# Optimization experiments

Hardware: AMD Instinct MI355X
Metric: run time of the kernel (lower is better)

## Reference

```python
import math
import jax
import jax.numpy as jnp
from jax import lax

D_MODEL = 1024
BATCH = 4
SEQ = 4096
DEPTH = 4

CTX_LEN = 256
GRID_W = 64
EPS = 1e-6

A_HEADS = 4
A_QK = 128
A_V = 256
A_WIDTH = A_HEADS * A_V
A_CHUNK = 64
F_BIAS_LO = 3.0
F_BIAS_HI = 6.0

B_HEADS = 8
B_QK = 64
B_V = 128
B_WIDTH = B_HEADS * B_V
B_QBLOCK = 128
ROPE_AXIS_DIM = B_QK // 2
ROPE_THETA = 10000.0

C_GROUPS = 4
C_GROUP_DIM = 256
C_WIDTH = C_GROUPS * C_GROUP_DIM

N_BRANCH = 3

COL_SIZES = (
    A_HEADS * A_QK, A_HEADS * A_QK, A_WIDTH, 4 * A_HEADS, A_WIDTH, A_WIDTH,
    B_HEADS * 2 * B_QK, B_HEADS * 2 * B_QK, B_WIDTH, B_WIDTH,
    C_WIDTH, C_WIDTH,
    N_BRANCH * D_MODEL,
)
D_IN = 2 * A_HEADS * A_QK + 3 * A_WIDTH + 4 * A_HEADS + 4 * B_HEADS * B_QK + 2 * B_WIDTH + 2 * C_WIDTH + N_BRANCH * D_MODEL


def rmsnorm(x, w):
    xf = x.astype(jnp.float32)
    y = xf * lax.rsqrt(jnp.mean(xf * xf, axis=-1, keepdims=True) + EPS)
    return (y * w.astype(jnp.float32)).astype(x.dtype)


def split_cols(p):
    parts, start = [], 0
    for size in COL_SIZES:
        parts.append(p[..., start:start + size])
        start += size
    return parts


def axial_rope_tables(n_tokens):
    rows = n_tokens // GRID_W
    row = jnp.repeat(jnp.arange(rows, dtype=jnp.float32), GRID_W)
    col = jnp.tile(jnp.arange(GRID_W, dtype=jnp.float32), rows)
    inv_freq = ROPE_THETA ** (-jnp.arange(0, ROPE_AXIS_DIM, 2, dtype=jnp.float32) / ROPE_AXIS_DIM)
    ang_r = row[:, None] * inv_freq
    ang_c = col[:, None] * inv_freq
    ex = lambda t: t[:, None, None, :]
    return (ex(jnp.cos(ang_r)), ex(jnp.sin(ang_r)), ex(jnp.cos(ang_c)), ex(jnp.sin(ang_c)))


def _rotate(x, cos, sin):
    x1, x2 = jnp.split(x, 2, axis=-1)
    return jnp.concatenate([x1 * cos - x2 * sin, x2 * cos + x1 * sin], axis=-1)


def apply_axial_rope(x, rope):
    cos_r, sin_r, cos_c, sin_c = rope
    xr, xc = jnp.split(x.astype(jnp.float32), 2, axis=-1)
    return jnp.concatenate([_rotate(xr, cos_r, sin_r), _rotate(xc, cos_c, sin_c)], axis=-1).astype(x.dtype)


def mlstm_prep(q, k, v, g, b_if):
    bsz, n, _ = q.shape
    heads = lambda t, d: t.astype(jnp.float32).reshape(bsz, n, A_HEADS, d).transpose(0, 2, 1, 3)
    qh = heads(q, A_QK)
    kh = heads(k, A_QK) * (A_QK ** -0.5)
    vh = heads(v, A_V)
    pre = (g.astype(jnp.float32).reshape(bsz, n, 4, A_HEADS)
           + b_if.astype(jnp.float32).reshape(4, A_HEADS)).transpose(2, 0, 3, 1)
    fwd = (pre[0], jax.nn.log_sigmoid(pre[1]))
    bwd = (pre[2], jax.nn.log_sigmoid(pre[3]))
    return qh, kh, vh, (fwd, bwd)


def mlstm_zero_state(bsz):
    return (jnp.zeros((bsz, A_HEADS, A_QK, A_V), jnp.float32),
            jnp.zeros((bsz, A_HEADS, A_QK), jnp.float32),
            jnp.zeros((bsz, A_HEADS), jnp.float32))


def mlstm_scan(q, k, v, ig, lf, state):
    bsz, nh, n, _ = q.shape
    nc = n // A_CHUNK

    def chunks(t):
        return jnp.moveaxis(t.reshape(bsz, nh, nc, A_CHUNK, *t.shape[3:]), 2, 0)

    tril = jnp.tril(jnp.ones((A_CHUNK, A_CHUNK), dtype=bool))

    def body(carry, inp):
        c_st, n_st, m_st = carry
        qc, kc, vc, ic, fc = inp
        b = jnp.cumsum(fc, axis=-1)
        dmat = jnp.where(tril, b[..., :, None] - b[..., None, :] + ic[..., None, :], -jnp.inf)
        inter = b + m_st[..., None]
        m_row = jnp.maximum(jnp.max(dmat, axis=-1), inter)
        a = jnp.exp(dmat - m_row[..., None]) * jnp.einsum('bhtd,bhsd->bhts', qc, kc)
        w_inter = jnp.exp(inter - m_row)
        num = jnp.einsum('bhts,bhsv->bhtv', a, vc) + w_inter[..., None] * jnp.einsum('bhtd,bhdv->bhtv', qc, c_st)
        den = jnp.sum(a, axis=-1) + w_inter * jnp.einsum('bhtd,bhd->bht', qc, n_st)
        h = num / jnp.maximum(jnp.abs(den), jnp.exp(-m_row))[..., None]
        b_last = b[..., -1]
        g = b_last[..., None] - b + ic
        m_new = jnp.maximum(b_last + m_st, jnp.max(g, axis=-1))
        wk = jnp.exp(g - m_new[..., None])
        decay = jnp.exp(b_last + m_st - m_new)
        c_new = decay[..., None, None] * c_st + jnp.einsum('bhsd,bhsv->bhdv', kc * wk[..., None], vc)
        n_new = decay[..., None] * n_st + jnp.einsum('bhs,bhsd->bhd', wk, kc)
        return (c_new, n_new, m_new), h

    state, h = lax.scan(body, state, (chunks(q), chunks(k), chunks(v), chunks(ig), chunks(lf)))
    return jnp.moveaxis(h, 0, 2).reshape(bsz, nh, n, v.shape[-1]), state


def mlstm_direction(q, k, v, ig, lf, state, reverse):
    if reverse:
        h, state = mlstm_scan(jnp.flip(q, 2), jnp.flip(k, 2), jnp.flip(v, 2), jnp.flip(ig, 2), jnp.flip(lf, 2), state)
        return jnp.flip(h, 2), state
    return mlstm_scan(q, k, v, ig, lf, state)


def mlstm_mixer(q, k, v, gates, q_c, k_c, v_c, gates_c):
    h_lat, h_ctx = [], []
    for d, reverse in enumerate((False, True)):
        ig_c, lf_c = gates_c[d]
        ig, lf = gates[d]
        hc_d, st = mlstm_direction(q_c, k_c, v_c, ig_c, lf_c, mlstm_zero_state(q_c.shape[0]), reverse)
        h_d, _ = mlstm_direction(q, k, v, ig, lf, st, reverse)
        h_lat.append(h_d)
        h_ctx.append(hc_d)
    return h_lat[0] + h_lat[1], h_ctx[0] + h_ctx[1]


def mlstm_out(h, o, z, a_norm_w):
    bsz, _, n, _ = h.shape
    hn = rmsnorm(h.transpose(0, 2, 1, 3), a_norm_w.reshape(A_HEADS, A_V)).reshape(bsz, n, A_WIDTH)
    return hn.astype(o.dtype) * jax.nn.sigmoid(o) * jax.nn.silu(z)


def diffattn_prep(q, k, v, q_norm_w, k_norm_w, rope):
    bsz, n, _ = q.shape
    qh = rmsnorm(q.reshape(bsz, n, B_HEADS, 2, B_QK), q_norm_w)
    kh = rmsnorm(k.reshape(bsz, n, B_HEADS, 2, B_QK), k_norm_w)
    if rope is not None:
        qh = apply_axial_rope(qh, rope)
        kh = apply_axial_rope(kh, rope)
    vh = v.reshape(bsz, n, B_HEADS, B_V).transpose(0, 2, 1, 3)
    return qh.transpose(0, 2, 3, 1, 4), kh.transpose(0, 2, 3, 1, 4), vh


def attend(q, k, v, lam):
    s = jnp.einsum('bhmqd,bhmkd->bhmqk', q, k, preferred_element_type=jnp.float32) * (B_QK ** -0.5)
    p = jax.nn.softmax(s, axis=-1)
    w = p[:, :, 0] - lam * p[:, :, 1]
    return jnp.einsum('bhqk,bhkv->bhqv', w.astype(v.dtype), v)


def attend_blocked(q, k, v, lam):
    bsz, nh, nm, n, d = q.shape
    nb = n // B_QBLOCK
    qb = jnp.moveaxis(q.reshape(bsz, nh, nm, nb, B_QBLOCK, d), 3, 0)
    o = lax.map(lambda blk: attend(blk, k, v, lam), qb)
    return jnp.moveaxis(o, 0, 2).reshape(bsz, nh, n, v.shape[-1])


def diffattn_out(o, subln_w, lam_init):
    bsz, _, n, _ = o.shape
    return (rmsnorm(o, subln_w) * (1.0 - lam_init)).transpose(0, 2, 1, 3).reshape(bsz, n, B_WIDTH)


def fourier_mix(u):
    bsz, n, _ = u.shape
    uf = u.astype(jnp.float32).reshape(bsz, n, C_GROUPS, C_GROUP_DIM)
    y = jnp.fft.fft2(uf, axes=(1, 3), norm="ortho").real
    return y.reshape(bsz, n, C_WIDTH).astype(u.dtype)


def merge(y_a, y_b, y_c, mg, w_a_out, w_b_out, w_c_out, w_out):
    g_a, g_b, g_c = jnp.split(jax.nn.sigmoid(mg), N_BRANCH, axis=-1)
    y = g_a * (y_a @ w_a_out) + g_b * (y_b @ w_b_out) + g_c * (y_c @ w_c_out)
    return y @ w_out


def hybrid_layer(x, ctx, sc, sc_ctx, rope, layer_idx, last, norm_w, w_ada, b_ada, w_in, b_if, a_norm_w,
                 q_norm_w, k_norm_w, lambda_q1, lambda_k1, lambda_q2, lambda_k2, subln_w,
                 w_a_out, w_b_out, w_c_out, w_out):
    shift, scale, gate = jnp.split((sc @ w_ada + b_ada)[:, None, :], 3, axis=-1)
    shift_c, scale_c, gate_c = jnp.split(sc_ctx @ w_ada + b_ada, 3)
    h = rmsnorm(x, norm_w) * (1.0 + scale) + shift
    hc = rmsnorm(ctx, norm_w) * (1.0 + scale_c) + shift_c
    aq, ak, av, ag, ao, az, bq, bk, bv, bz, cu, cz, mg = split_cols(h @ w_in)
    aq_c, ak_c, av_c, ag_c, ao_c, az_c, bq_c, bk_c, bv_c, bz_c, cu_c, cz_c, mg_c = split_cols(hc @ w_in)

    qa, ka, va, ga = mlstm_prep(aq, ak, av, ag, b_if)
    qa_c, ka_c, va_c, ga_c = mlstm_prep(aq_c, ak_c, av_c, ag_c, b_if)
    h_a, h_a_c = mlstm_mixer(qa, ka, va, ga, qa_c, ka_c, va_c, ga_c)
    y_a = mlstm_out(h_a, ao, az, a_norm_w)

    lam_init = 0.8 - 0.6 * math.exp(-0.3 * layer_idx)
    f32 = jnp.float32
    lam = (jnp.exp(jnp.sum(lambda_q1.astype(f32) * lambda_k1.astype(f32)))
           - jnp.exp(jnp.sum(lambda_q2.astype(f32) * lambda_k2.astype(f32))) + lam_init)
    qb, kb, vb = diffattn_prep(bq, bk, bv, q_norm_w, k_norm_w, rope)
    qb_c, kb_c, vb_c = diffattn_prep(bq_c, bk_c, bv_c, q_norm_w, k_norm_w, None)
    o_b = attend_blocked(qb, jnp.concatenate([kb_c, kb], axis=3), jnp.concatenate([vb_c, vb], axis=2), lam)
    y_b = diffattn_out(o_b, subln_w, lam_init) * jax.nn.silu(bz)

    y_c = fourier_mix(cu) * jax.nn.silu(cz)

    x = x + gate * merge(y_a, y_b, y_c, mg, w_a_out, w_b_out, w_c_out, w_out)
    if not last:
        y_a_c = mlstm_out(h_a_c, ao_c, az_c, a_norm_w)
        y_b_c = diffattn_out(attend(qb_c, kb_c, vb_c, lam), subln_w, lam_init) * jax.nn.silu(bz_c)
        y_c_c = fourier_mix(cu_c) * jax.nn.silu(cz_c)
        ctx = ctx + gate_c * merge(y_a_c, y_b_c, y_c_c, mg_c, w_a_out, w_b_out, w_c_out, w_out)
    return x, ctx


def setup_inputs(seed: int = 0) -> dict:
    key = jax.random.key(seed)
    ks = jax.random.split(key, 24)
    f32 = jnp.float32
    nrm = lambda k, shape, s: jax.random.normal(k, shape, f32) * s
    f_base = jnp.linspace(F_BIAS_LO, F_BIAS_HI, A_HEADS, dtype=f32)
    zeros_h = jnp.zeros((A_HEADS,), f32)
    b_if = jnp.concatenate([zeros_h, f_base, zeros_h, f_base])[None, :] + nrm(ks[8], (DEPTH, 4 * A_HEADS), 0.1)
    return {
        "x": nrm(ks[0], (BATCH, SEQ, D_MODEL), 1.0),
        "c": nrm(ks[1], (BATCH, D_MODEL), 1.0),
        "ctx": nrm(ks[2], (BATCH, CTX_LEN, D_MODEL), 1.0),
        "c_ctx": nrm(ks[3], (D_MODEL,), 1.0),
        "norm_w": 1.0 + nrm(ks[4], (DEPTH, D_MODEL), 0.02),
        "w_ada": nrm(ks[5], (DEPTH, D_MODEL, 3 * D_MODEL), 0.5 * D_MODEL ** -0.5),
        "b_ada": nrm(ks[6], (DEPTH, 3 * D_MODEL), 0.02),
        "w_in": nrm(ks[7], (DEPTH, D_MODEL, D_IN), D_MODEL ** -0.5),
        "b_if": b_if,
        "a_norm_w": 1.0 + nrm(ks[9], (DEPTH, A_WIDTH), 0.02),
        "q_norm_w": 1.0 + nrm(ks[10], (DEPTH, B_QK), 0.02),
        "k_norm_w": 1.0 + nrm(ks[11], (DEPTH, B_QK), 0.02),
        "lambda_q1": nrm(ks[12], (DEPTH, B_QK), 0.1),
# ... rest of the reference not shown
```

## Files before the change

kernel.hip:

```cpp
#include <hip/hip_runtime.h>
#include <hip/hip_cooperative_groups.h>
#include <cstdio>
#include <cstdint>
namespace cg = cooperative_groups;

#define LAS __attribute__((address_space(3)))
typedef unsigned short bf16_t;
typedef short bf16x8 __attribute__((ext_vector_type(8)));
typedef float f32x4 __attribute__((ext_vector_type(4)));
typedef float f32x16 __attribute__((ext_vector_type(16)));
typedef unsigned u32x4 __attribute__((ext_vector_type(4)));
typedef unsigned u32x2 __attribute__((ext_vector_type(2)));

constexpr int NTHREADS = 512;
constexpr int LDS_BYTES = 144 * 1024;
constexpr int NB = 4, SEQ = 4096, CTXL = 256, TB = 4352, NTOK = NB * TB, DM = 1024, DIN = 13328, DEPTH = 4;
constexpr int NNAT = 11264, NTR = 2560;
constexpr float EPS = 1e-6f;
constexpr float LOG2E = 1.4426950408889634f;

constexpr size_t WS_CTL = 0;
constexpr size_t WS_MOD = 65536;
constexpr size_t WS_T2A = 311296;
constexpr size_t WS_T2B = 573440;
constexpr size_t WS_F2T = 835584;
constexpr size_t WS_G2T = 901120;
constexpr size_t WS_T1 = 1048576;
constexpr size_t WS_WNAT = 68157440;
constexpr size_t WS_WTR = 91226112;
constexpr size_t WS_WOUT = 96468992;
constexpr size_t WS_H = 104857600;
constexpr size_t WS_GATES = 140509184;
constexpr size_t WS_CTXS = 141623296;
constexpr size_t WS_AQ = 145817600;
constexpr size_t WS_AK = 163643392;
constexpr size_t WS_AKT = 181469184;
constexpr size_t WS_AVT = 199294976;
constexpr size_t WS_BVT = 234946560;
constexpr size_t WS_AO = 270598144;
constexpr size_t WS_AZ = 306249728;
// ... 225 lines not shown
                    for (int n = 0; n < 2; ++n) acc[a][b][m][n] = (f32x4){0.f, 0.f, 0.f, 0.f};
        cur = nxt; cA = nA; cB = nB; ++ui;
        if constexpr (ALIGN_EPI) { if (wr == 1) PG8_BAR; }
    }
    PG8_WAIT_V(0);
    if constexpr (!ALIGN_EPI) { if (wr == 0) PG8_BAR; }
    PG8_BAR;
#undef PG8_SA
#undef PG8_SB
#undef PG8_STAGE
#undef PG8_LDA
#undef PG8_LDB
#undef PG8_MMA
#undef PG8_WAIT_V
#undef PG8_WAIT_L
#undef PG8_BAR
#undef PG8_SCHED
}

__device__ __forceinline__ u32x4 pack8(const f32x4& v0, const f32x4& v1) {
    u32x4 o; o[0] = cvtpk(v0[0], v0[1]); o[1] = cvtpk(v0[2], v0[3]); o[2] = cvtpk(v1[0], v1[1]); o[3] = cvtpk(v1[2], v1[3]); return o;
}

struct SchedNat {
    static constexpr int BHALF_ROWS = 128; static __device__ __forceinline__ int bmap(int R) { return R; }
    const char* H; const char* W; int G, c;
    __device__ bool next(int i, Unit& u) const {
        if (!tile_order((long)i * G + c, NTOK / 256, NNAT / 256, u.pm, u.pn)) return false;
        u.a = H + (size_t)u.pm * 256 * 2048; u.b = W + (size_t)u.pn * 256 * 2048; u.aux = 0; return true;
    }
};
struct EpiNat {
    static constexpr bool PERM = true, CHAIN = false;
    unsigned char* ws;
    __device__ __forceinline__ void operator()(const f32x4 (&acc)[2][2][4][2], const Unit& u, int wr, int wc, int fr, int fq) const {
        const int colt = u.pn * 256;
        size_t base; int ld, c0; float scale = 1.f;
        if (colt < 512) { base = WS_AQ; ld = 512; c0 = colt; }
        else if (colt < 1024) { base = WS_AK; ld = 512; c0 = colt - 512; scale = 0.08838834764831845f; }
        else if (colt < 8192) { const int s = (colt - 1024) >> 10; ld = 1024; c0 = (colt - 1024) & 1023;
            base = s == 0 ? WS_AO : s == 1 ? WS_AZ : s == 2 ? WS_BQ : s == 3 ? WS_BK : s == 4 ? WS_BZ : s == 5 ? WS_CU : WS_CZ; }
        else { base = WS_MG; ld = 3072; c0 = colt - 8192; }
        bf16_t* O = (bf16_t*)(ws + base);
        const int row0 = u.pm * 256 + wr * 64 + fr, col0 = c0 + wc * 32 + 8 * fq;
#pragma unroll
        for (int ai = 0; ai < 2; ++ai)
#pragma unroll
            for (int m = 0; m < 4; ++m) { bf16_t* rowp = O + (size_t)(row0 + ai * 128 + m * 16) * ld + col0;
#pragma unroll
                for (int bj = 0; bj < 2; ++bj) *(u32x4*)(rowp + bj * 128) = pack8(acc[ai][bj][m][0] * scale, acc[ai][bj][m][1] * scale); }
    }
};
struct SchedTr {
    static constexpr int BHALF_ROWS = 128; static __device__ __forceinline__ int bmap(int R) { return R; }
    const char* H; const char* W; int G, c;
    __device__ bool next(int i, Unit& u) const {
        if (!tile_order((long)i * G + c, NTR / 256, NTOK / 256, u.pm, u.pn)) return false;
        u.a = W + (size_t)u.pm * 256 * 2048; u.b = H + (size_t)u.pn * 256 * 2048; u.aux = 0; return true;
    }
};
struct EpiTr {
    static constexpr bool PERM = true, CHAIN = false;
    unsigned char* ws;
    __device__ __forceinline__ void operator()(const f32x4 (&acc)[2][2][4][2], const Unit& u, int wr, int wc, int fr, int fq) const {
        const int rt = u.pm * 256;
        size_t base; int nrows, r0; float scale = 1.f;
        if (rt < 512) { base = WS_AKT; nrows = 512; r0 = rt; scale = 0.08838834764831845f; }
        else if (rt < 1536) { base = WS_AVT; nrows = 1024; r0 = rt - 512; }
        else { base = WS_BVT; nrows = 1024; r0 = rt - 1536; }
        const int tt0 = u.pn * 256, b = tt0 / TB, tb0 = tt0 - b * TB;
        bf16_t* O = (bf16_t*)(ws + base) + ((size_t)b * nrows + r0) * TB + tb0;
        const int row0 = wr * 64 + fr, col0 = wc * 32 + 8 * fq;
#pragma unroll
        for (int ai = 0; ai < 2; ++ai)
#pragma unroll
            for (int m = 0; m < 4; ++m) { bf16_t* rowp = O + (size_t)(row0 + ai * 128 + m * 16) * TB + col0;
#pragma unroll
                for (int bj = 0; bj < 2; ++bj) *(u32x4*)(rowp + bj * 128) = pack8(acc[ai][bj][m][0] * scale, acc[ai][bj][m][1] * scale); }
    }
};
struct SchedF1L {
    static constexpr int BHALF_ROWS = 16; static __device__ __forceinline__ int bmap(int R) { return 64 * (R & 7) + (R >> 3); }
    const char* T2A; const char* CU; int G, c;
    __device__ bool next(int i, Unit& u) const {
        const long L = (long)i * G + c; if (L >= 4 * 2 * 64) return false;
        const int g = (int)(L >> 7), rem = (int)(L & 127); u.pm = rem >> 6; const int bt = rem & 63, b = bt >> 4, tl = bt & 15; u.pn = bt; u.aux = g;
        u.a = T2A + (size_t)u.pm * 256 * 512; u.b = CU + ((size_t)b * TB + 256 + 512 * (tl >> 1) + 32 * (tl & 1)) * 2048 + (size_t)g * 512; return true;
    }
};
struct EpiF1L {
    static constexpr bool PERM = true, CHAIN = false;
    unsigned char* ws;
    __device__ __forceinline__ void operator()(const f32x4 (&acc)[2][2][4][2], const Unit& u, int wr, int wc, int fr, int fq) const {
        const int part = u.pm, g = u.aux, b = u.pn >> 4, tl = u.pn & 15, a8 = 8 * (tl >> 1), n20 = 32 * (tl & 1);
        bf16_t* Z = (bf16_t*)(ws + WS_ZTL);
        const int row0 = wr * 64 + fr;
#pragma unroll
        for (int ai = 0; ai < 2; ++ai)
#pragma unroll
// ... 122 lines not shown
        if (skipctx) u.pm = (u.pm >> 4) * 17 + 1 + (u.pm & 15);
        const size_t ybase = br == 0 ? WS_AO : (br == 1 ? WS_BZ : WS_CZ);
        u.a = ws + ybase + (size_t)u.pm * 256 * 2048; u.b = ws + WS_WOUT + (size_t)br * 2097152 + (size_t)u.pn * 256 * 2048; u.aux = br; return true;
    }
};
struct SchedM1Cq {
    static constexpr int BHALF_ROWS = 128; static __device__ __forceinline__ int bmap(int R) { return R; }
    const char* ws; int pm, pn;
    __device__ bool next(int i, Unit& u) const {
        if (i >= 3) return false; const int br = i; u.pm = pm; u.pn = pn;
        const size_t ybase = br == 0 ? WS_AO : (br == 1 ? WS_BZ : WS_CZ);
        u.a = ws + ybase + (size_t)pm * 256 * 2048; u.b = ws + WS_WOUT + (size_t)br * 2097152 + (size_t)pn * 256 * 2048; u.aux = br; return true;
    }
};
struct EpiM1C {
    static constexpr bool PERM = true, CHAIN = true;
    unsigned char* ws;
    __device__ __forceinline__ float epl(float g) const { return 1.f + __expf(-fminf(fmaxf(g, -30.f), 30.f)); }
    __device__ __forceinline__ bool chain(f32x4 (&acc)[2][2][4][2], const Unit& u, int wr, int wc, int fr, int fq) const {
        const bf16_t* MG = (const bf16_t*)(ws + WS_MG);
        bf16_t* YM = (bf16_t*)(ws + WS_H);
        const int br = u.aux;
        const int row0 = u.pm * 256 + wr * 64 + fr, col0 = u.pn * 256 + wc * 32 + 8 * fq;
        const int brn = br < 2 ? br + 1 : br;
#pragma unroll
        for (int ai = 0; ai < 2; ++ai) {
            u32x4 gc[4][2], gn[4][2];
#pragma unroll
            for (int m = 0; m < 4; ++m) { const size_t row = (size_t)(row0 + ai * 128 + m * 16);
#pragma unroll
                for (int bj = 0; bj < 2; ++bj) { const int col = col0 + bj * 128;
                    gc[m][bj] = *(const u32x4*)(MG + row * 3072 + br * 1024 + col); gn[m][bj] = *(const u32x4*)(MG + row * 3072 + brn * 1024 + col); } }
#pragma unroll
            for (int m = 0; m < 4; ++m) { const size_t row = (size_t)(row0 + ai * 128 + m * 16);
#pragma unroll
                for (int bj = 0; bj < 2; ++bj) { const int col = col0 + bj * 128;
                    const u32x4 g = gc[m][bj], gnn = gn[m][bj];
                    float f[8];
                    if (br < 2) {
#pragma unroll
                        for (int q = 0; q < 4; ++q) { f[2 * q] = epl(bf_lo(gnn[q])) * __builtin_amdgcn_rcpf(epl(bf_lo(g[q]))); f[2 * q + 1] = epl(bf_hi(gnn[q])) * __builtin_amdgcn_rcpf(epl(bf_hi(g[q]))); } }
                    else {
#pragma unroll
                        for (int q = 0; q < 4; ++q) { f[2 * q] = __builtin_amdgcn_rcpf(epl(bf_lo(g[q]))); f[2 * q + 1] = __builtin_amdgcn_rcpf(epl(bf_hi(g[q]))); } }
                    f32x4 v0 = acc[ai][bj][m][0], v1 = acc[ai][bj][m][1];
                    v0[0] *= f[0]; v0[1] *= f[1]; v0[2] *= f[2]; v0[3] *= f[3]; v1[0] *= f[4]; v1[1] *= f[5]; v1[2] *= f[6]; v1[3] *= f[7];
                    if (br < 2) { acc[ai][bj][m][0] = v0; acc[ai][bj][m][1] = v1; }
                    else *(u32x4*)(YM + row * 1024 + col) = pack8(v0, v1); } }
        }
        return br == 2;
    }
};
struct EpiM2 {
    static constexpr bool PERM = false, CHAIN = false;
    const float* xsrc; const float* csrc; float* xdst; float* cdst; const float* mod;
    __device__ __forceinline__ void operator()(const f32x4 (&acc)[2][2][4][2], const Unit& u, int wr, int wc, int fr, int fq) const {
        const int tt0 = u.pm * 256, b = tt0 / TB, tb0 = tt0 - b * TB;
        const bool isctx = tb0 < 256;
        const float* src = isctx ? csrc + (size_t)b * 256 * 1024 : xsrc + ((size_t)b * 4096 + (tb0 - 256)) * 1024;
        float* dst = isctx ? cdst + (size_t)b * 256 * 1024 : xdst + ((size_t)b * 4096 + (tb0 - 256)) * 1024;
        const float* gate = mod + (isctx ? 4 : b) * 3072 + 2048;
        const int row0 = wr * 64 + fr, col0 = u.pn * 256 + wc * 32 + 4 * fq;
        f32x4 gv[2][2];
#pragma unroll
        for (int bj = 0; bj < 2; ++bj)
#pragma unroll
            for (int n = 0; n < 2; ++n) gv[bj][n] = *(const f32x4*)(gate + col0 + bj * 128 + n * 16);
#pragma unroll
        for (int ai = 0; ai < 2; ++ai)
#pragma unroll
            for (int m = 0; m < 4; ++m) { const size_t ro = (size_t)(row0 + ai * 128 + m * 16) * 1024 + col0;
#pragma unroll
                for (int bj = 0; bj < 2; ++bj)
#pragma unroll
                    for (int n = 0; n < 2; ++n) { const size_t o = ro + bj * 128 + n * 16;
                        *(f32x4*)(dst + o) = *(const f32x4*)(src + o) + gv[bj][n] * acc[ai][bj][m][n]; } }
    }
};

__device__ __forceinline__ void convert_item(const Params& p, LAS unsigned char* lds, int l, int item) {
    const int tid = tid_opaque();
    const int kt = item & 15, nt = item >> 4;
    const float* src; size_t src_ld; int c0; bf16_t* dst;
    if (nt < 176) { const int n = nt * 64; c0 = n < 1024 ? n : (n < 5120 ? n + 1040 : n + 2064);
        src = p.in[7] + (size_t)l * DM * DIN; src_ld = DIN; dst = (bf16_t*)(p.ws + WS_WNAT) + (size_t)n * 1024; }
    else if (nt < 216) { const int n = (nt - 176) * 64; c0 = n < 512 ? n + 512 : (n < 1536 ? n + 512 : n + 4624);
        src = p.in[7] + (size_t)l * DM * DIN; src_ld = DIN; dst = (bf16_t*)(p.ws + WS_WTR) + (size_t)n * 1024; }
    else { const int j = (nt - 216) >> 4, n = ((nt - 216) & 15) * 64; c0 = n;
        const float* w0 = p.in[17]; const float* w1 = p.in[18]; const float* w2 = p.in[19]; const float* w3 = p.in[20];
        asm volatile("" : "+s"(w0), "+s"(w1), "+s"(w2), "+s"(w3));
        src = (j == 0 ? w0 : j == 1 ? w1 : j == 2 ? w2 : w3) + (size_t)l * DM * DM; src_ld = DM; dst = (bf16_t*)(p.ws + WS_WOUT) + (size_t)j * DM * DM + (size_t)n * 1024; }
    LAS float* T = (LAS float*)(lds + 65536);
    const int k0 = kt * 64;
#pragma unroll
    for (int i = 0; i < 2; ++i) { const int idx = tid + 512 * i, kk = idx >> 4, c4 = (idx & 15) * 4;
        const f32x4 v = *(const f32x4*)(src + (size_t)(k0 + kk) * src_ld + c0 + c4);
        T[kk * 65 + c4] = v[0]; T[kk * 65 + c4 + 1] = v[1]; T[kk * 65 + c4 + 2] = v[2]; T[kk * 65 + c4 + 3] = v[3]; }
    __syncthreads();
    { const int n = tid >> 3, ks = (tid & 7) * 8;
      u32x4 o;
#pragma unroll
      for (int j = 0; j < 4; ++j) o[j] = cvtpk(T[(ks + 2 * j) * 65 + n], T[(ks + 2 * j + 1) * 65 + n]);
      *(u32x4*)(dst + (size_t)n * 1024 + k0 + ks) = o; }
    __syncthreads();
}
constexpr int N_CONV_ITEMS = 280 * 16;

__device__ __forceinline__ void phase0(const Params& p, LAS unsigned char* lds) {
    const int tid = tid_opaque(), G = gridDim.x, bid = blockIdx.x;
    LAS float* ctab = (LAS float*)lds;
    LAS float* sc = (LAS float*)(lds + 16384);
    LAS float* red = (LAS float*)(lds + 40960);
    for (int i = tid; i < 4096; i += 512) ctab[i] = cospif((float)i * (1.f / 2048.f));
    for (int i = tid; i < 5 * 1024; i += 512) { const float v = i < 4096 ? p.in[1][i] : p.in[3][i - 4096]; sc[i] = v / (1.f + expf(-v)); }
    __syncthreads();
    const int n_mod = 192, n_t1 = 2, n_t2 = 32;
    const int total = n_mod + n_t1 + n_t2 + N_CONV_ITEMS;
    for (int item = bid; item < total; item += G) {
        if (item < n_mod) {
            const int l = item / 48, j0 = (item % 48) * 64, col = tid & 63, kp = tid >> 6;
            const float* w = p.in[5] + ((size_t)l * 1024 + kp * 128) * 3072 + j0 + col;
            float a0 = 0.f, a1 = 0.f, a2 = 0.f, a3 = 0.f, a4 = 0.f;
#pragma unroll 8
            for (int k = 0; k < 128; ++k) { const float wv = w[(size_t)k * 3072]; const int kk = kp * 128 + k;
                a0 += sc[kk] * wv; a1 += sc[1024 + kk] * wv; a2 += sc[2048 + kk] * wv; a3 += sc[3072 + kk] * wv; a4 += sc[4096 + kk] * wv; }
            red[(kp * 5 + 0) * 64 + col] = a0; red[(kp * 5 + 1) * 64 + col] = a1; red[(kp * 5 + 2) * 64 + col] = a2; red[(kp * 5 + 3) * 64 + col] = a3; red[(kp * 5 + 4) * 64 + col] = a4;
            __syncthreads();
            if (tid < 320) { const int v = tid >> 6, c = tid & 63; float s = p.in[6][(size_t)l * 3072 + j0 + c];
#pragma unroll
// ... 221 lines not shown
    LAS f32x4* xch = (LAS f32x4*)lds;
#pragma unroll
    for (int D = 0; D < 8; ++D) { const f32x4 give = mp == 0 ? O[1][D] * sc1 : O[0][D] * sc0; xch[(w * 8 + D) * 64 + lane] = give; }
    __syncthreads();
    float ss = 0.f;
#pragma unroll
    for (int D = 0; D < 8; ++D) { const f32x4 got = xch[((w ^ 1) * 8 + D) * 64 + lane]; const f32x4 mine = mp == 0 ? O[0][D] * sc0 : O[1][D] * sc1;
        O[0][D] = mine + got;
#pragma unroll
        for (int i = 0; i < 4; ++i) ss += O[0][D][i] * O[0][D][i]; }
    ss += __shfl_xor(ss, 16); ss += __shfl_xor(ss, 32);
    const float rinv = rsqrtf(ss * (1.f / 128.f) + EPS) * (1.f - lam_init);
    bf16_t* bz = (bf16_t*)(p.ws + WS_BZ) + ((size_t)(b * TB + q0 + 32 * pr + 16 * mp + fr)) * 1024 + h * 128;
    const float* sw = p.in[16] + l * 128;
#pragma unroll
    for (int D = 0; D < 8; ++D) { const int dv = 16 * D + 4 * fg;
        const u32x2 z = *(const u32x2*)(bz + dv); const f32x4 wv = *(const f32x4*)(sw + dv);
        const float y0 = O[0][D][0] * rinv * wv[0] * silu(bf_lo(z[0])), y1 = O[0][D][1] * rinv * wv[1] * silu(bf_hi(z[0]));
        const float y2 = O[0][D][2] * rinv * wv[2] * silu(bf_lo(z[1])), y3 = O[0][D][3] * rinv * wv[3] * silu(bf_hi(z[1]));
        u32x2 o; o[0] = cvtpk(y0, y1); o[1] = cvtpk(y2, y3); *(u32x2*)(bz + dv) = o; }
    __syncthreads();
}
__device__ __forceinline__ void attn_item(const Params& p, LAS unsigned char* lds, int l, int b, int h, int q0, int nkt) {
    const int lane = threadIdx.x & 63;
    const float mbw = 8.f * wave_max(fabsf(p.in[10][l * 64 + lane])) * wave_max(fabsf(p.in[11][l * 64 + lane])) * LOG2E;
    if (__builtin_amdgcn_readfirstlane(mbw < 64.f ? 1 : 0)) attn_body<false>(p, lds, l, b, h, q0, nkt);
    else attn_body<true>(p, lds, l, b, h, q0, nkt);
}

__device__ __forceinline__ void mlstm_item(const Params& p, LAS unsigned char* lds, int item) {
    const int tid = tid_opaque(), w = tid >> 6, lane = tid & 63, fr = lane & 15, fg = lane >> 4;
    const int sl = item & 1, dir = (item >> 1) & 1, h = (item >> 2) & 3, b = item >> 4;
    constexpr int S272 = 272, S144 = 144;
    constexpr int OQ = 0, OK_ = 17408, OKT = 34816, OVT = 53248, OA = 71680, OCT = 80896, OVEC = 115712;
    LAS unsigned char* QS = lds + OQ; LAS unsigned char* KS = lds + OK_; LAS unsigned char* KT = lds + OKT;
    LAS unsigned char* VT = lds + OVT; LAS unsigned char* AS = lds + OA; LAS unsigned char* CT = lds + OCT;
    LAS float* ve = (LAS float*)(lds + OVEC);
    LAS float* vM = ve + 64;
    LAS float* vwi = ve + 128;
    LAS float* vwk = ve + 192;
    LAS float* vemr = ve + 256;
    LAS float* vden = ve + 320;
    LAS float* vn = ve + 384;
    LAS float* vsc = ve + 640;
    const bf16_t* AQ = (const bf16_t*)(p.ws + WS_AQ) + (size_t)b * TB * 512 + h * 128;
    const bf16_t* AK = (const bf16_t*)(p.ws + WS_AK) + (size_t)b * TB * 512 + h * 128;
    const bf16_t* AKT = (const bf16_t*)(p.ws + WS_AKT) + ((size_t)b * 512 + h * 128) * TB;
    const bf16_t* AVT = (const bf16_t*)(p.ws + WS_AVT) + ((size_t)b * 1024 + h * 256 + sl * 128) * TB;
    const float* GT = (const float*)(p.ws + WS_GATES) + (size_t)b * TB * 16 + (dir * 2) * 4 + h;
    bf16_t* HO = (bf16_t*)(p.ws + (dir ? WS_HB : WS_HF)) + (size_t)b * TB * 1024 + h * 256 + sl * 128;
    for (int i = tid; i < 128 * S272 / 4; i += 512) ((LAS unsigned*)CT)[i] = 0u;
    if (tid < 256) vn[tid] = 0.f;
    f32x4 cst[8];
#pragma unroll
    for (int i = 0; i < 8; ++i) cst[i] = (f32x4){0.f, 0.f, 0.f, 0.f};
    float m_st = 0.f;
    const int qr0 = tid >> 4, qcc = tid & 15;
    const int tr0 = tid >> 3, tcc = tid & 7;
    auto chunk_tb0 = [&](int c) -> int { return dir == 0 ? 64 * c : (c < 4 ? 256 - 64 * (c + 1) : 4352 - 64 * (c - 3)); };
    u32x4 gq0, gq1, gk0, gk1, gt0, gt1, gv0, gv1; float gig = 0.f, glf = 0.f;
    auto issue = [&](int c) {
        const int tb0 = chunk_tb0(c);
        gq0 = *(const u32x4*)(AQ + (size_t)(tb0 + qr0) * 512 + qcc * 8); gq1 = *(const u32x4*)(AQ + (size_t)(tb0 + qr0 + 32) * 512 + qcc * 8);
        gk0 = *(const u32x4*)(AK + (size_t)(tb0 + qr0) * 512 + qcc * 8); gk1 = *(const u32x4*)(AK + (size_t)(tb0 + qr0 + 32) * 512 + qcc * 8);
        gt0 = *(const u32x4*)(AKT + (size_t)tr0 * TB + tb0 + tcc * 8); gt1 = *(const u32x4*)(AKT + (size_t)(tr0 + 64) * TB + tb0 + tcc * 8);
        gv0 = *(const u32x4*)(AVT + (size_t)tr0 * TB + tb0 + tcc * 8); gv1 = *(const u32x4*)(AVT + (size_t)(tr0 + 64) * TB + tb0 + tcc * 8);
        if (w == 0) { gig = GT[(size_t)(tb0 + lane) * 16]; glf = GT[(size_t)(tb0 + lane) * 16 + 4]; }
    };
    auto commit = [&]() {
        *(LAS u32x4*)(QS + qr0 * S272 + qcc * 16) = gq0; *(LAS u32x4*)(QS + (qr0 + 32) * S272 + qcc * 16) = gq1;
        *(LAS u32x4*)(KS + qr0 * S272 + qcc * 16) = gk0; *(LAS u32x4*)(KS + (qr0 + 32) * S272 + qcc * 16) = gk1;
        *(LAS u32x4*)(KT + tr0 * S144 + tcc * 16) = gt0; *(LAS u32x4*)(KT + (tr0 + 64) * S144 + tcc * 16) = gt1;
        *(LAS u32x4*)(VT + tr0 * S144 + tcc * 16) = gv0; *(LAS u32x4*)(VT + (tr0 + 64) * S144 + tcc * 16) = gv1;
    };
    issue(0); commit();
    float ig_c = gig, lf_c = glf;
    __syncthreads();
    for (int c = 0; c < 68; ++c) {
        const int tb0 = chunk_tb0(c);
        const int np = c & 1;
        if (c + 1 < 68) issue(c + 1);
        if (w == 0) {
            float bcum = lf_c, e;
            if (dir == 0) {
#pragma unroll
                for (int o = 1; o < 64; o <<= 1) { const float t = __shfl_up(bcum, o); if (lane >= o) bcum += t; }
            } else {
#pragma unroll
                for (int o = 1; o < 64; o <<= 1) { const float t = __shfl_down(bcum, o); if (lane + o < 64) bcum += t; }
            }
            e = ig_c - bcum;
            float cm = e;
            if (dir == 0) {
#pragma unroll
                for (int o = 1; o < 64; o <<= 1) { const float t = __shfl_up(cm, o); if (lane >= o) cm = fmaxf(cm, t); }
// ... 7 lines not shown
            const float E = fmaxf(m_st, emax);
            ve[lane] = e; vM[lane] = Mv; vwi[lane] = __expf(m_st - Mv); vemr[lane] = __expf(-(bcum + Mv)); vwk[lane] = __expf(e - E);
            if (lane == 0) vsc[0] = __expf(m_st - E);
            m_st = btot + E;
            ig_c = gig; lf_c = glf;
        }
        f32x4 st[2];
        { const int sm = w >> 1, tn0 = 2 * (w & 1);
          st[0] = (f32x4){0.f, 0.f, 0.f, 0.f}; st[1] = st[0];
#pragma unroll
          for (int ks = 0; ks < 4; ++ks) { const bf16x8 af = *(const LAS bf16x8*)(KS + (16 * sm + fr) * S272 + ks * 64 + fg * 16);
#pragma unroll
              for (int j = 0; j < 2; ++j) { const bf16x8 bfr = *(const LAS bf16x8*)(QS + (16 * (tn0 + j) + fr) * S272 + ks * 64 + fg * 16); st[j] = MFMA16(af, bfr, st[j]); } } }
        __syncthreads();
        { const int sm = w >> 1, tn0 = 2 * (w & 1);
#pragma unroll
          for (int j = 0; j < 2; ++j) { const int t = 16 * (tn0 + j) + fr; const float Mt = vM[t]; float v[4];
#pragma unroll
              for (int i = 0; i < 4; ++i) { const int s = 16 * sm + 4 * fg + i; const bool ok = dir == 0 ? (s <= t) : (s >= t);
                  const float f = __expf(ve[s] - Mt); v[i] = ok ? st[j][i] * f : 0.f; }
              u32x2 o; o[0] = cvtpk(v[0], v[1]); o[1] = cvtpk(v[2], v[3]);
              *(LAS u32x2*)(AS + t * S144 + (16 * sm + 4 * fg) * 2) = o; } }
        { const int dk = tid >> 2, seg = tid & 3; LAS unsigned char* rowp = KT + dk * S144 + seg * 32;
          u32x4 a = *(LAS u32x4*)rowp, bb = *(LAS u32x4*)(rowp + 16); float sum = 0.f;
#pragma unroll
          for (int q = 0; q < 4; ++q) { const int s = seg * 16 + 2 * q; const float x0 = bf_lo(a[q]) * vwk[s], x1 = bf_hi(a[q]) * vwk[s + 1]; a[q] = cvtpk(x0, x1); sum += bf_lo(a[q]) + bf_hi(a[q]); }
#pragma unroll
          for (int q = 0; q < 4; ++q) { const int s = seg * 16 + 8 + 2 * q; const float x0 = bf_lo(bb[q]) * vwk[s], x1 = bf_hi(bb[q]) * vwk[s + 1]; bb[q] = cvtpk(x0, x1); sum += bf_lo(bb[q]) + bf_hi(bb[q]); }
          *(LAS u32x4*)rowp = a; *(LAS u32x4*)(rowp + 16) = bb;
          sum += __shfl_xor(sum, 1); sum += __shfl_xor(sum, 2);
          if (seg == 0) vn[(np ^ 1) * 128 + dk] = vsc[0] * vn[np * 128 + dk] + sum; }
        __syncthreads();
        { const int t = tid >> 3, part = tid & 7;
          const u32x4 a = *(const LAS u32x4*)(AS + t * S144 + part * 16);
          float ds = 0.f;
#pragma unroll
          for (int q = 0; q < 4; ++q) ds += bf_lo(a[q]) + bf_hi(a[q]);
          const u32x4 q0 = *(const LAS u32x4*)(QS + t * S272 + part * 32), q1 = *(const LAS u32x4*)(QS + t * S272 + part * 32 + 16);
          const LAS float* nn = vn + np * 128 + part * 16; float qn = 0.f;
#pragma unroll
          for (int q = 0; q < 4; ++q) { qn += bf_lo(q0[q]) * nn[2 * q] + bf_hi(q0[q]) * nn[2 * q + 1]; qn += bf_lo(q1[q]) * nn[8 + 2 * q] + bf_hi(q1[q]) * nn[8 + 2 * q + 1]; }
          ds += __shfl_xor(ds, 1); ds += __shfl_xor(ds, 2); ds += __shfl_xor(ds, 4);
          qn += __shfl_xor(qn, 1); qn += __shfl_xor(qn, 2); qn += __shfl_xor(qn, 4);
          if (part == 0) vden[t] = ds + vwi[t] * qn; }
        f32x4 n1[4], n2[4];
        {
#pragma unroll
          for (int j = 0; j < 4; ++j) { n1[j] = (f32x4){0.f, 0.f, 0.f, 0.f}; n2[j] = n1[j]; }
#pragma unroll
          for (int ks = 0; ks < 2; ++ks) { const bf16x8 af = *(const LAS bf16x8*)(VT + (16 * w + fr) * S144 + ks * 64 + fg * 16);
#pragma unroll
// ... 62 lines not shown
#define P (*(const Params*)kp)
#define LAUNDER() do { KP _k = (KP)__builtin_amdgcn_kernarg_segment_ptr(); asm volatile("" : "+s"(_k)); kp = _k; } while (0)
    cg::grid_group grid = cg::this_grid();
    LAS unsigned char* lds = (LAS unsigned char*)dyn_lds;
    volatile LAS unsigned* st = (volatile LAS unsigned*)(lds + LDS_BYTES - 16);
    if (threadIdx.x == 0) { st[0] = 0u; st[1] = 0u; st[2] = 0u; st[3] = 0u; }
    __syncthreads();
    unsigned* ctl = (unsigned*)(P.ws + WS_CTL);
    XcdBarrier xb = xcd_barrier_post(ctl, st);
    const int G = gridDim.x, bid = blockIdx.x, tid = threadIdx.x;

    phase0(P, lds);
    grid.sync();

#pragma unroll 1
    for (int l = 0; l < DEPTH; ++l) {
        const bool last = (l == DEPTH - 1);
        LAUNDER();
        phase_prenorm(P, lds, l);
        LAUNDER();
        if (l > 0) { for (int item = bid; item < N_CONV_ITEMS; item += G) convert_item(P, lds, l, item); }
        xcd_barrier(xb);
        LAUNDER();
        { SchedNat S{(const char*)(P.ws + WS_H), (const char*)(P.ws + WS_WNAT), G, bid}; EpiNat E{P.ws};
          gemm_phase<true, true>(lds, 1024, 2048u, 2048u, S, E); }
        LAUNDER();
        { SchedTr S{(const char*)(P.ws + WS_H), (const char*)(P.ws + WS_WTR), G, bid}; EpiTr E{P.ws};
          gemm_phase<true, true>(lds, 1024, 2048u, 2048u, S, E); }
        xcd_barrier(xb);
        LAUNDER();
        phase_qkprep(P, lds, l);
        LAUNDER();
        { SchedF1L S{(const char*)(P.ws + WS_T2A), (const char*)(P.ws + WS_CU), G, bid}; EpiF1L E{P.ws};
          gemm_phase(lds, 256, 512u, 2048u, S, E); }
        LAUNDER();
        { SchedF1C S{(const char*)(P.ws + WS_T2A), (const char*)(P.ws + WS_CU), G, G - 1 - bid}; EpiF1C E{P.ws};
          gemm_phase(lds, 256, 512u, 2048u, S, E); }
        xcd_barrier(xb);
        LAUNDER();
        {
            { SchedFA S{(const char*)(P.ws + WS_ZTL), (const char*)(P.ws + WS_F2T), G, bid}; EpiFA E{P.ws};
              gemm_phase<true, false>(lds, 128, 256u, 256u, S, E); }
            unsigned* cb = ctl + 12288 + 1024 * l;
            unsigned* fa_done = cb; unsigned* ml_done = cb + 64; unsigned* ctxf_done = cb + 128; unsigned* ctxa_done = cb + 192; unsigned* ctxo_done = cb + 256; unsigned* ctxm_done = cb + 320;
            publish_add_wt(fa_done);
            LAUNDER();
            unsigned* counter = ctl + 4096 + 64 * l;
            const int nc = last ? 0 : 1;
            const int e0 = 64, e1 = e0 + 16 * nc, e2 = e1 + 64 * nc, e3 = e2 + 640, e4 = e3 + 16 * nc, e5 = e4 + 16 * nc, e6 = e5 + 16 * nc, e7 = e6 + 384, e8 = e7 + 256, e9 = e8 + 256;
            for (;;) {
// ... 66 lines not shown
```

Baseline: 6.797 ms.

## Drop transposed K projection, merge input GEMM phases, build K^T from LDS

Removes the transposed mLSTM K output (AKT) from the transposed input GEMM, shrinking it from 2560 to 2048 rows and trimming the matching weight conversion items. The mLSTM chunk kernel now builds the scaled K^T tile by reading K columns from the natural-layout K already held in LDS, which removes one global load stream per chunk. The natural and transposed GEMMs are merged into a single tile schedule so their tails overlap. The gating epilogue is also simplified to load the gate values inline instead of prefetching them into register arrays. The trade is strided 16-bit LDS reads in the attention path and slightly more branching in the shared epilogue.

```diff
diff --git a/kernel.hip b/kernel.hip
--- a/kernel.hip
+++ b/kernel.hip
@@ -15,7 +15,7 @@
 constexpr int NTHREADS = 512;
 constexpr int LDS_BYTES = 144 * 1024;
 constexpr int NB = 4, SEQ = 4096, CTXL = 256, TB = 4352, NTOK = NB * TB, DM = 1024, DIN = 13328, DEPTH = 4;
-constexpr int NNAT = 11264, NTR = 2560;
+constexpr int NNAT = 11264, NTR = 2048;
 constexpr float EPS = 1e-6f;
 constexpr float LOG2E = 1.4426950408889634f;
 
@@ -287,59 +287,36 @@
     u32x4 o; o[0] = cvtpk(v0[0], v0[1]); o[1] = cvtpk(v0[2], v0[3]); o[2] = cvtpk(v1[0], v1[1]); o[3] = cvtpk(v1[2], v1[3]); return o;
 }
 
-struct SchedNat {
+struct SchedIn {
     static constexpr int BHALF_ROWS = 128; static __device__ __forceinline__ int bmap(int R) { return R; }
-    const char* H; const char* W; int G, c;
+    const char* H; const char* WN; const char* WT; int G, c;
     __device__ bool next(int i, Unit& u) const {
-        if (!tile_order((long)i * G + c, NTOK / 256, NNAT / 256, u.pm, u.pn)) return false;
-        u.a = H + (size_t)u.pm * 256 * 2048; u.b = W + (size_t)u.pn * 256 * 2048; u.aux = 0; return true;
-    }
-};
-struct EpiNat {
+        const long L = (long)i * G + c;
+        if (L < 2992) { tile_order(L, NTOK / 256, NNAT / 256, u.pm, u.pn); u.a = H + (size_t)u.pm * 256 * 2048; u.b = WN + (size_t)u.pn * 256 * 2048; u.aux = 0; return true; }
+        if (!tile_order(L - 2992, NTR / 256, NTOK / 256, u.pm, u.pn)) return false;
+        u.a = WT + (size_t)u.pm * 256 * 2048; u.b = H + (size_t)u.pn * 256 * 2048; u.aux = 1; return true;
+    }
+};
+struct EpiIn {
     static constexpr bool PERM = true, CHAIN = false;
     unsigned char* ws;
     __device__ __forceinline__ void operator()(const f32x4 (&acc)[2][2][4][2], const Unit& u, int wr, int wc, int fr, int fq) const {
-        const int colt = u.pn * 256;
-        size_t base; int ld, c0; float scale = 1.f;
-        if (colt < 512) { base = WS_AQ; ld = 512; c0 = colt; }
-        else if (colt < 1024) { base = WS_AK; ld = 512; c0 = colt - 512; scale = 0.08838834764831845f; }
-        else if (colt < 8192) { const int s = (colt - 1024) >> 10; ld = 1024; c0 = (colt - 1024) & 1023;
-            base = s == 0 ? WS_AO : s == 1 ? WS_AZ : s == 2 ? WS_BQ : s == 3 ? WS_BK : s == 4 ? WS_BZ : s == 5 ? WS_CU : WS_CZ; }
-        else { base = WS_MG; ld = 3072; c0 = colt - 8192; }
+        size_t base; int ld, c0, r0; float scale = 1.f;
+        if (u.aux == 0) { const int colt = u.pn * 256; r0 = u.pm * 256;
+            if (colt < 512) { base = WS_AQ; ld = 512; c0 = colt; }
+            else if (colt < 1024) { base = WS_AK; ld = 512; c0 = colt - 512; scale = 0.08838834764831845f; }
+            else if (colt < 8192) { const int s = (colt - 1024) >> 10; ld = 1024; c0 = (colt - 1024) & 1023;
+                base = s == 0 ? WS_AO : s == 1 ? WS_AZ : s == 2 ? WS_BQ : s == 3 ? WS_BK : s == 4 ? WS_BZ : s == 5 ? WS_CU : WS_CZ; }
+            else { base = WS_MG; ld = 3072; c0 = colt - 8192; } }
+        else { const int rt = u.pm * 256, tt0 = u.pn * 256, b = tt0 / TB, tb0 = tt0 - b * TB; ld = TB;
+            if (rt < 1024) { base = WS_AVT; r0 = b * 1024 + rt; } else { base = WS_BVT; r0 = b * 1024 + rt - 1024; }
+            c0 = tb0; }
         bf16_t* O = (bf16_t*)(ws + base);
-        const int row0 = u.pm * 256 + wr * 64 + fr, col0 = c0 + wc * 32 + 8 * fq;
+        const int row0 = r0 + wr * 64 + fr, col0 = c0 + wc * 32 + 8 * fq;
 #pragma unroll
         for (int ai = 0; ai < 2; ++ai)
 #pragma unroll
             for (int m = 0; m < 4; ++m) { bf16_t* rowp = O + (size_t)(row0 + ai * 128 + m * 16) * ld + col0;
-#pragma unroll
-                for (int bj = 0; bj < 2; ++bj) *(u32x4*)(rowp + bj * 128) = pack8(acc[ai][bj][m][0] * scale, acc[ai][bj][m][1] * scale); }
-    }
-};
-struct SchedTr {
-    static constexpr int BHALF_ROWS = 128; static __device__ __forceinline__ int bmap(int R) { return R; }
-    const char* H; const char* W; int G, c;
-    __device__ bool next(int i, Unit& u) const {
-        if (!tile_order((long)i * G + c, NTR / 256, NTOK / 256, u.pm, u.pn)) return false;
-        u.a = W + (size_t)u.pm * 256 * 2048; u.b = H + (size_t)u.pn * 256 * 2048; u.aux = 0; return true;
-    }
-};
-struct EpiTr {
-    static constexpr bool PERM = true, CHAIN = false;
-    unsigned char* ws;
-    __device__ __forceinline__ void operator()(const f32x4 (&acc)[2][2][4][2], const Unit& u, int wr, int wc, int fr, int fq) const {
-        const int rt = u.pm * 256;
-        size_t base; int nrows, r0; float scale = 1.f;
-        if (rt < 512) { base = WS_AKT; nrows = 512; r0 = rt; scale = 0.08838834764831845f; }
-        else if (rt < 1536) { base = WS_AVT; nrows = 1024; r0 = rt - 512; }
-        else { base = WS_BVT; nrows = 1024; r0 = rt - 1536; }
-        const int tt0 = u.pn * 256, b = tt0 / TB, tb0 = tt0 - b * TB;
-        bf16_t* O = (bf16_t*)(ws + base) + ((size_t)b * nrows + r0) * TB + tb0;
-        const int row0 = wr * 64 + fr, col0 = wc * 32 + 8 * fq;
-#pragma unroll
-        for (int ai = 0; ai < 2; ++ai)
-#pragma unroll
-            for (int m = 0; m < 4; ++m) { bf16_t* rowp = O + (size_t)(row0 + ai * 128 + m * 16) * TB + col0;
 #pragma unroll
                 for (int bj = 0; bj < 2; ++bj) *(u32x4*)(rowp + bj * 128) = pack8(acc[ai][bj][m][0] * scale, acc[ai][bj][m][1] * scale); }
     }
@@ -508,24 +485,17 @@
         bf16_t* YM = (bf16_t*)(ws + WS_H);
         const int br = u.aux;
         const int row0 = u.pm * 256 + wr * 64 + fr, col0 = u.pn * 256 + wc * 32 + 8 * fq;
-        const int brn = br < 2 ? br + 1 : br;
-#pragma unroll
-        for (int ai = 0; ai < 2; ++ai) {
-            u32x4 gc[4][2], gn[4][2];
+#pragma unroll
+        for (int ai = 0; ai < 2; ++ai)
 #pragma unroll
             for (int m = 0; m < 4; ++m) { const size_t row = (size_t)(row0 + ai * 128 + m * 16);
 #pragma unroll
                 for (int bj = 0; bj < 2; ++bj) { const int col = col0 + bj * 128;
-                    gc[m][bj] = *(const u32x4*)(MG + row * 3072 + br * 1024 + col); gn[m][bj] = *(const u32x4*)(MG + row * 3072 + brn * 1024 + col); } }
-#pragma unroll
-            for (int m = 0; m < 4; ++m) { const size_t row = (size_t)(row0 + ai * 128 + m * 16);
-#pragma unroll
-                for (int bj = 0; bj < 2; ++bj) { const int col = col0 + bj * 128;
-                    const u32x4 g = gc[m][bj], gnn = gn[m][bj];
+                    const u32x4 g = *(const u32x4*)(MG + row * 3072 + br * 1024 + col);
                     float f[8];
-                    if (br < 2) {
-#pragma unroll
-                        for (int q = 0; q < 4; ++q) { f[2 * q] = epl(bf_lo(gnn[q])) * __builtin_amdgcn_rcpf(epl(bf_lo(g[q]))); f[2 * q + 1] = epl(bf_hi(gnn[q])) * __builtin_amdgcn_rcpf(epl(bf_hi(g[q]))); } }
+                    if (br < 2) { const u32x4 gn = *(const u32x4*)(MG + row * 3072 + (br + 1) * 1024 + col);
+#pragma unroll
+                        for (int q = 0; q < 4; ++q) { f[2 * q] = epl(bf_lo(gn[q])) * __builtin_amdgcn_rcpf(epl(bf_lo(g[q]))); f[2 * q + 1] = epl(bf_hi(gn[q])) * __builtin_amdgcn_rcpf(epl(bf_hi(g[q]))); } }
                     else {
 #pragma unroll
                         for (int q = 0; q < 4; ++q) { f[2 * q] = __builtin_amdgcn_rcpf(epl(bf_lo(g[q]))); f[2 * q + 1] = __builtin_amdgcn_rcpf(epl(bf_hi(g[q]))); } }
@@ -533,7 +503,6 @@
                     v0[0] *= f[0]; v0[1] *= f[1]; v0[2] *= f[2]; v0[3] *= f[3]; v1[0] *= f[4]; v1[1] *= f[5]; v1[2] *= f[6]; v1[3] *= f[7];
                     if (br < 2) { acc[ai][bj][m][0] = v0; acc[ai][bj][m][1] = v1; }
                     else *(u32x4*)(YM + row * 1024 + col) = pack8(v0, v1); } }
-        }
         return br == 2;
     }
 };
@@ -570,9 +539,9 @@
     const float* src; size_t src_ld; int c0; bf16_t* dst;
     if (nt < 176) { const int n = nt * 64; c0 = n < 1024 ? n : (n < 5120 ? n + 1040 : n + 2064);
         src = p.in[7] + (size_t)l * DM * DIN; src_ld = DIN; dst = (bf16_t*)(p.ws + WS_WNAT) + (size_t)n * 1024; }
-    else if (nt < 216) { const int n = (nt - 176) * 64; c0 = n < 512 ? n + 512 : (n < 1536 ? n + 512 : n + 4624);
+    else if (nt < 208) { const int n = (nt - 176) * 64; c0 = n < 1024 ? n + 1024 : n + 5136;
         src = p.in[7] + (size_t)l * DM * DIN; src_ld = DIN; dst = (bf16_t*)(p.ws + WS_WTR) + (size_t)n * 1024; }
-    else { const int j = (nt - 216) >> 4, n = ((nt - 216) & 15) * 64; c0 = n;
+    else { const int j = (nt - 208) >> 4, n = ((nt - 208) & 15) * 64; c0 = n;
         const float* w0 = p.in[17]; const float* w1 = p.in[18]; const float* w2 = p.in[19]; const float* w3 = p.in[20];
         asm volatile("" : "+s"(w0), "+s"(w1), "+s"(w2), "+s"(w3));
         src = (j == 0 ? w0 : j == 1 ? w1 : j == 2 ? w2 : w3) + (size_t)l * DM * DM; src_ld = DM; dst = (bf16_t*)(p.ws + WS_WOUT) + (size_t)j * DM * DM + (size_t)n * 1024; }
@@ -590,7 +559,7 @@
       *(u32x4*)(dst + (size_t)n * 1024 + k0 + ks) = o; }
     __syncthreads();
 }
-constexpr int N_CONV_ITEMS = 280 * 16;
+constexpr int N_CONV_ITEMS = 272 * 16;
 
 __device__ __forceinline__ void phase0(const Params& p, LAS unsigned char* lds) {
     const int tid = tid_opaque(), G = gridDim.x, bid = blockIdx.x;
@@ -858,7 +827,7 @@
     __syncthreads();
 }
 __device__ __forceinline__ void attn_item(const Params& p, LAS unsigned char* lds, int l, int b, int h, int q0, int nkt) {
-    const int lane = threadIdx.x & 63;
+    const int lane = tid_opaque() & 63;
     const float mbw = 8.f * wave_max(fabsf(p.in[10][l * 64 + lane])) * wave_max(fabsf(p.in[11][l * 64 + lane])) * LOG2E;
     if (__builtin_amdgcn_readfirstlane(mbw < 64.f ? 1 : 0)) attn_body<false>(p, lds, l, b, h, q0, nkt);
     else attn_body<true>(p, lds, l, b, h, q0, nkt);
@@ -881,7 +850,6 @@
     LAS float* vsc = ve + 640;
     const bf16_t* AQ = (const bf16_t*)(p.ws + WS_AQ) + (size_t)b * TB * 512 + h * 128;
     const bf16_t* AK = (const bf16_t*)(p.ws + WS_AK) + (size_t)b * TB * 512 + h * 128;
-    const bf16_t* AKT = (const bf16_t*)(p.ws + WS_AKT) + ((size_t)b * 512 + h * 128) * TB;
     const bf16_t* AVT = (const bf16_t*)(p.ws + WS_AVT) + ((size_t)b * 1024 + h * 256 + sl * 128) * TB;
     const float* GT = (const float*)(p.ws + WS_GATES) + (size_t)b * TB * 16 + (dir * 2) * 4 + h;
     bf16_t* HO = (bf16_t*)(p.ws + (dir ? WS_HB : WS_HF)) + (size_t)b * TB * 1024 + h * 256 + sl * 128;
@@ -894,19 +862,17 @@
     const int qr0 = tid >> 4, qcc = tid & 15;
     const int tr0 = tid >> 3, tcc = tid & 7;
     auto chunk_tb0 = [&](int c) -> int { return dir == 0 ? 64 * c : (c < 4 ? 256 - 64 * (c + 1) : 4352 - 64 * (c - 3)); };
-    u32x4 gq0, gq1, gk0, gk1, gt0, gt1, gv0, gv1; float gig = 0.f, glf = 0.f;
+    u32x4 gq0, gq1, gk0, gk1, gv0, gv1; float gig = 0.f, glf = 0.f;
     auto issue = [&](int c) {
         const int tb0 = chunk_tb0(c);
         gq0 = *(const u32x4*)(AQ + (size_t)(tb0 + qr0) * 512 + qcc * 8); gq1 = *(const u32x4*)(AQ + (size_t)(tb0 + qr0 + 32) * 512 + qcc * 8);
         gk0 = *(const u32x4*)(AK + (size_t)(tb0 + qr0) * 512 + qcc * 8); gk1 = *(const u32x4*)(AK + (size_t)(tb0 + qr0 + 32) * 512 + qcc * 8);
-        gt0 = *(const u32x4*)(AKT + (size_t)tr0 * TB + tb0 + tcc * 8); gt1 = *(const u32x4*)(AKT + (size_t)(tr0 + 64) * TB + tb0 + tcc * 8);
         gv0 = *(const u32x4*)(AVT + (size_t)tr0 * TB + tb0 + tcc * 8); gv1 = *(const u32x4*)(AVT + (size_t)(tr0 + 64) * TB + tb0 + tcc * 8);
         if (w == 0) { gig = GT[(size_t)(tb0 + lane) * 16]; glf = GT[(size_t)(tb0 + lane) * 16 + 4]; }
     };
     auto commit = [&]() {
         *(LAS u32x4*)(QS + qr0 * S272 + qcc * 16) = gq0; *(LAS u32x4*)(QS + (qr0 + 32) * S272 + qcc * 16) = gq1;
         *(LAS u32x4*)(KS + qr0 * S272 + qcc * 16) = gk0; *(LAS u32x4*)(KS + (qr0 + 32) * S272 + qcc * 16) = gk1;
-        *(LAS u32x4*)(KT + tr0 * S144 + tcc * 16) = gt0; *(LAS u32x4*)(KT + (tr0 + 64) * S144 + tcc * 16) = gt1;
         *(LAS u32x4*)(VT + tr0 * S144 + tcc * 16) = gv0; *(LAS u32x4*)(VT + (tr0 + 64) * S144 + tcc * 16) = gv1;
     };
     issue(0); commit();
@@ -960,11 +926,17 @@
               u32x2 o; o[0] = cvtpk(v[0], v[1]); o[1] = cvtpk(v[2], v[3]);
               *(LAS u32x2*)(AS + t * S144 + (16 * sm + 4 * fg) * 2) = o; } }
         { const int dk = tid >> 2, seg = tid & 3; LAS unsigned char* rowp = KT + dk * S144 + seg * 32;
-          u32x4 a = *(LAS u32x4*)rowp, bb = *(LAS u32x4*)(rowp + 16); float sum = 0.f;
-#pragma unroll
-          for (int q = 0; q < 4; ++q) { const int s = seg * 16 + 2 * q; const float x0 = bf_lo(a[q]) * vwk[s], x1 = bf_hi(a[q]) * vwk[s + 1]; a[q] = cvtpk(x0, x1); sum += bf_lo(a[q]) + bf_hi(a[q]); }
-#pragma unroll
-          for (int q = 0; q < 4; ++q) { const int s = seg * 16 + 8 + 2 * q; const float x0 = bf_lo(bb[q]) * vwk[s], x1 = bf_hi(bb[q]) * vwk[s + 1]; bb[q] = cvtpk(x0, x1); sum += bf_lo(bb[q]) + bf_hi(bb[q]); }
+          u32x4 a, bb; float sum = 0.f;
+#pragma unroll
+          for (int q = 0; q < 4; ++q) { const int s = seg * 16 + 2 * q;
+              const float x0 = __uint_as_float((unsigned)(*(const LAS unsigned short*)(KS + s * S272 + dk * 2)) << 16) * vwk[s];
+              const float x1 = __uint_as_float((unsigned)(*(const LAS unsigned short*)(KS + (s + 1) * S272 + dk * 2)) << 16) * vwk[s + 1];
+              a[q] = cvtpk(x0, x1); sum += bf_lo(a[q]) + bf_hi(a[q]); }
+#pragma unroll
+          for (int q = 0; q < 4; ++q) { const int s = seg * 16 + 8 + 2 * q;
+              const float x0 = __uint_as_float((unsigned)(*(const LAS unsigned short*)(KS + s * S272 + dk * 2)) << 16) * vwk[s];
+              const float x1 = __uint_as_float((unsigned)(*(const LAS unsigned short*)(KS + (s + 1) * S272 + dk * 2)) << 16) * vwk[s + 1];
+              bb[q] = cvtpk(x0, x1); sum += bf_lo(bb[q]) + bf_hi(bb[q]); }
           *(LAS u32x4*)rowp = a; *(LAS u32x4*)(rowp + 16) = bb;
           sum += __shfl_xor(sum, 1); sum += __shfl_xor(sum, 2);
           if (seg == 0) vn[(np ^ 1) * 128 + dk] = vsc[0] * vn[np * 128 + dk] + sum; }
@@ -1073,10 +1045,7 @@
         if (l > 0) { for (int item = bid; item < N_CONV_ITEMS; item += G) convert_item(P, lds, l, item); }
         xcd_barrier(xb);
         LAUNDER();
-        { SchedNat S{(const char*)(P.ws + WS_H), (const char*)(P.ws + WS_WNAT), G, bid}; EpiNat E{P.ws};
-          gemm_phase<true, true>(lds, 1024, 2048u, 2048u, S, E); }
-        LAUNDER();
-        { SchedTr S{(const char*)(P.ws + WS_H), (const char*)(P.ws + WS_WTR), G, bid}; EpiTr E{P.ws};
+        { SchedIn S{(const char*)(P.ws + WS_H), (const char*)(P.ws + WS_WNAT), (const char*)(P.ws + WS_WTR), G, bid}; EpiIn E{P.ws};
           gemm_phase<true, true>(lds, 1024, 2048u, 2048u, S, E); }
         xcd_barrier(xb);
         LAUNDER();
```

After: 6.710 ms. About the same (-1.3%).
